# Kernel optimization log

Measured on AMD Instinct MI355X. Metric: run time of the kernel, lower is better.

## Reference

```python
import jax, jax.numpy as jnp
from jax import lax

D_MODEL = 1024
BATCH = 8
SEQ = 2048
DEPTH = 4

D_FF = 2816
N_EVEN = (DEPTH + 1) // 2
N_ODD = DEPTH // 2
N_ADA = 9
EPS = 1e-6
NEG_INF = -1e30
Q_BLOCK = 128

CONV_WIDTH = 512
CONV_TAPS = 3
MLA_HEADS = 8
MLA_NOPE = 64
MLA_ROPE = 32
MLA_V = 64
Q_LORA = 256
KV_LORA = 128
ROPE_THETA = 10000.0
HY_IN = 3 * CONV_WIDTH + Q_LORA + KV_LORA + MLA_ROPE
HY_MIX = CONV_WIDTH + MLA_HEADS * MLA_V
NSA_HEADS = 16
NSA_KV_HEADS = 2
NSA_GROUP = NSA_HEADS // NSA_KV_HEADS
NSA_DK = 64
CMP_BLOCK = 32
CMP_STRIDE = 16
CMP_HID = 128
SLC_BLOCK = 64
N_SEL = 8
WINDOW = 512
FORCE_SCORE = 1e4
NSA_KV_W = 2 * NSA_KV_HEADS * NSA_DK
NSA_IN = NSA_HEADS * NSA_DK + 3 * NSA_KV_W + 3 * NSA_HEADS


def rms_norm(x, g):
    xf = x.astype(jnp.float32)
    y = xf * lax.rsqrt(jnp.mean(xf * xf, axis=-1, keepdims=True) + EPS)
    return (y * g.astype(jnp.float32)).astype(x.dtype)


def modulate(x, g, shift, scale):
    return rms_norm(x, g) * (1 + scale[:, None]) + shift[:, None]


def swiglu(h, w13, w2):
    a, b = jnp.split(h @ w13, 2, axis=-1)
    return (jax.nn.silu(a) * b) @ w2


def masked_softmax(s, mask):
    s = jnp.where(mask, s.astype(jnp.float32), NEG_INF)
    m = jnp.max(s, axis=-1, keepdims=True)
    p = jnp.exp(s - m) * mask
    return p / jnp.maximum(jnp.sum(p, axis=-1, keepdims=True), 1e-20)


def rope_tables(positions):
    half = MLA_ROPE // 2
    inv = ROPE_THETA ** (-jnp.arange(half, dtype=jnp.float32) / half)
    ang = positions.astype(jnp.float32)[..., None] * inv
    return jnp.cos(ang), jnp.sin(ang)


def apply_rope(t, cos, sin):
    half = t.shape[-1] // 2
    t1 = t[..., :half].astype(jnp.float32)
    t2 = t[..., half:].astype(jnp.float32)
    return jnp.concatenate([t1 * cos - t2 * sin, t1 * sin + t2 * cos], axis=-1).astype(t.dtype)


def to_blocks(t, nqb):
    return jnp.moveaxis(t.reshape(t.shape[0], nqb, Q_BLOCK, *t.shape[2:]), 1, 0)


def from_blocks(o):
    o = jnp.moveaxis(o, 0, 1)
    return o.reshape(o.shape[0], o.shape[1] * o.shape[2], *o.shape[3:])


def short_conv(u, conv_w):
    ch = u.shape[-1]
    return lax.conv_general_dilated(
        u, conv_w[:, None, :], window_strides=(1,), padding=((CONV_TAPS - 1, 0),),
        dimension_numbers=('NWC', 'WIO', 'NWC'), feature_group_count=ch)


def mla_attention(q_nope, q_rope, k_nope, k_rope, v):
    S = q_nope.shape[1]
    nqb = S // Q_BLOCK
    scale = (MLA_NOPE + MLA_ROPE) ** -0.5
    kpos = jnp.arange(S)

    def block(args):
        i, qn, qr = args
        s = (jnp.einsum('bqhd,bkhd->bhqk', qn, k_nope)
             + jnp.einsum('bqhd,bkd->bhqk', qr, k_rope)) * scale
        qpos = i * Q_BLOCK + jnp.arange(Q_BLOCK)
        p = masked_softmax(s, kpos[None, :] <= qpos[:, None])
        return jnp.einsum('bhqk,bkhd->bqhd', p.astype(v.dtype), v)

    o = lax.map(block, (jnp.arange(nqb), to_blocks(q_nope, nqb), to_blocks(q_rope, nqb)))
    return from_blocks(o)


def hybrid_conv_mla(h, cos, sin, w_in, conv_w, q_norm, kv_norm, w_uq, w_ukv, w_out):
    B, S, _ = h.shape
    z = h @ w_in
    cw = CONV_WIDTH
    u, gate_c, gate_b, cq, ckv, kr = jnp.split(
        z, [cw, 2 * cw, 3 * cw, 3 * cw + Q_LORA, 3 * cw + Q_LORA + KV_LORA], axis=-1)
    y_conv = gate_b * short_conv(gate_c * u, conv_w)
    q = (rms_norm(cq, q_norm) @ w_uq).reshape(B, S, MLA_HEADS, MLA_NOPE + MLA_ROPE)
    q_nope, q_rope = q[..., :MLA_NOPE], apply_rope(q[..., MLA_NOPE:], cos[:, :, None], sin[:, :, None])
    kv = (rms_norm(ckv, kv_norm) @ w_ukv).reshape(B, S, MLA_HEADS, MLA_NOPE + MLA_V)
    k_nope, v = kv[..., :MLA_NOPE], kv[..., MLA_NOPE:]
    k_rope = apply_rope(kr, cos, sin)
    y_att = mla_attention(q_nope, q_rope, k_nope, k_rope, v).reshape(B, S, MLA_HEADS * MLA_V)
    return jnp.concatenate([y_conv, y_att], axis=-1) @ w_out


def nsa_attention(h, w_in, cmp_pe, cmp_w1, cmp_w2, gate_b, w_out):
    B, S, _ = h.shape
    G, R, DK = NSA_KV_HEADS, NSA_GROUP, NSA_DK
    dt = h.dtype
    z = h @ w_in
    qd = NSA_HEADS * DK
    q, kv_c, kv_s, kv_w, g = jnp.split(
        z, [qd, qd + NSA_KV_W, qd + 2 * NSA_KV_W, qd + 3 * NSA_KV_W], axis=-1)
    q = q.reshape(B, S, G, R, DK)
    gates = jax.nn.sigmoid(g + gate_b).reshape(B, S, G, R, 3)
    kv_c = kv_c.reshape(B, S, 2, G, DK)
    kv_s = kv_s.reshape(B, S, 2, G, DK)
    kv_w = kv_w.reshape(B, S, 2, G, DK)

    nc = (S - CMP_BLOCK) // CMP_STRIDE + 1
    cidx = jnp.arange(nc)[:, None] * CMP_STRIDE + jnp.arange(CMP_BLOCK)[None, :]

    def compress(t, pe, w1, w2):
        blk = t[:, cidx] + pe[:, None, :]
        blk = jnp.moveaxis(blk, 3, 2).reshape(B, nc, G, CMP_BLOCK * DK)
        return jax.nn.silu(blk @ w1) @ w2

    k_cmp = compress(kv_c[:, :, 0], cmp_pe[0], cmp_w1[0], cmp_w2[0])
    v_cmp = compress(kv_c[:, :, 1], cmp_pe[1], cmp_w1[1], cmp_w2[1])
    cmp_end = jnp.arange(nc) * CMP_STRIDE + CMP_BLOCK - 1

    ns = S // SLC_BLOCK
    n_sel = min(N_SEL, ns)
    cs = jnp.arange(nc)[:, None] * CMP_STRIDE
    ss = jnp.arange(ns)[None, :] * SLC_BLOCK
    overlap = jnp.clip(jnp.minimum(cs + CMP_BLOCK, ss + SLC_BLOCK) - jnp.maximum(cs, ss), 0, None)
    agg = overlap.astype(jnp.float32) / CMP_BLOCK
    blk_idx = jnp.arange(ns)
    k_slc = kv_s[:, :, 0].reshape(B, ns, SLC_BLOCK, G, DK).transpose(0, 3, 1, 2, 4)
    v_slc = kv_s[:, :, 1].reshape(B, ns, SLC_BLOCK, G, DK).transpose(0, 3, 1, 2, 4)
    bi = jnp.arange(B)[:, None, None, None]
    gi = jnp.arange(G)[None, :, None, None]

    pad = ((0, 0), (WINDOW, 0), (0, 0), (0, 0))
    k_win = jnp.pad(kv_w[:, :, 0], pad)
    v_win = jnp.pad(kv_w[:, :, 1], pad)
    scale = DK ** -0.5
    nqb = S // Q_BLOCK

    def block(args):
        i, qb, gb = args
        t = i * Q_BLOCK + jnp.arange(Q_BLOCK)
        s_c = jnp.einsum('bqgrd,bngd->bgrqn', qb, k_cmp) * scale
        p_c = masked_softmax(s_c, cmp_end[None, :] <= t[:, None])
        o_c = jnp.einsum('bgrqn,bngd->bqgrd', p_c.astype(dt), v_cmp)
        imp = jnp.einsum('bgrqn,nj->bgqj', p_c, agg)
        cur = t // SLC_BLOCK
        forced = ((blk_idx[None, :] == 0) | (blk_idx[None, :] == cur[:, None])
                  | (blk_idx[None, :] == cur[:, None] - 1))
        causal_blk = blk_idx[None, :] * SLC_BLOCK <= t[:, None]
        imp = jnp.where(forced, FORCE_SCORE, jnp.where(causal_blk, imp, NEG_INF))
        _, sel = lax.top_k(imp, n_sel)
        ks = k_slc[bi, gi, sel].reshape(B, G, Q_BLOCK, n_sel * SLC_BLOCK, DK)
        vs = v_slc[bi, gi, sel].reshape(B, G, Q_BLOCK, n_sel * SLC_BLOCK, DK)
        kpos_s = (sel[..., None] * SLC_BLOCK + jnp.arange(SLC_BLOCK)).reshape(B, G, Q_BLOCK, -1)
        s_s = jnp.einsum('bqgrd,bgqkd->bgrqk', qb, ks) * scale
        p_s = masked_softmax(s_s, kpos_s[:, :, None] <= t[:, None])
        o_s = jnp.einsum('bgrqk,bgqkd->bqgrd', p_s.astype(dt), vs)
        kw = lax.dynamic_slice_in_dim(k_win, i * Q_BLOCK, WINDOW + Q_BLOCK, axis=1)
        vw = lax.dynamic_slice_in_dim(v_win, i * Q_BLOCK, WINDOW + Q_BLOCK, axis=1)
        kpos_w = i * Q_BLOCK - WINDOW + jnp.arange(WINDOW + Q_BLOCK)
        mask_w = ((kpos_w[None, :] <= t[:, None]) & (kpos_w[None, :] > t[:, None] - WINDOW)
                  & (kpos_w[None, :] >= 0))
        s_w = jnp.einsum('bqgrd,bkgd->bgrqk', qb, kw) * scale
        p_w = masked_softmax(s_w, mask_w)
        o_w = jnp.einsum('bgrqk,bkgd->bqgrd', p_w.astype(dt), vw)
        return gb[..., 0:1] * o_c + gb[..., 1:2] * o_s + gb[..., 2:3] * o_w

    o = lax.map(block, (jnp.arange(nqb), to_blocks(q, nqb), to_blocks(gates, nqb)))
    return from_blocks(o).reshape(B, S, NSA_HEADS * DK) @ w_out


def setup_inputs(seed: int = 0) -> dict:
    key = jax.random.key(seed)
    ks = jax.random.split(key, 24)
    nrm = lambda k, shape, s: jax.random.normal(k, shape, jnp.float32) * s
    D = D_MODEL
    return {
        "x": nrm(ks[0], (BATCH, SEQ, D), 1.0),
        "c": nrm(ks[1], (BATCH, D), 1.0),
        "positions": (jnp.arange(SEQ, dtype=jnp.int32)[None, :]
                      + jax.random.randint(ks[2], (BATCH, 1), 0, 1024, dtype=jnp.int32)),
        "ada_w": nrm(ks[3], (DEPTH, D, N_ADA * D), 0.5 * D ** -0.5),
        "ada_b": nrm(ks[4], (DEPTH, N_ADA * D), 0.02),
        "norm_g": 1.0 + nrm(ks[5], (DEPTH, 3, D), 0.02),
        "final_g": 1.0 + nrm(ks[6], (D,), 0.02),
        "ff_w13": nrm(ks[7], (DEPTH, 2, D, 2 * D_FF), D ** -0.5),
        "ff_w2": nrm(ks[8], (DEPTH, 2, D_FF, D), D_FF ** -0.5),
        "hy_w_in": nrm(ks[9], (N_EVEN, D, HY_IN), D ** -0.5),
        "hy_conv_w": nrm(ks[10], (N_EVEN, CONV_TAPS, CONV_WIDTH), CONV_TAPS ** -0.5),
        "hy_q_norm": 1.0 + nrm(ks[11], (N_EVEN, Q_LORA), 0.02),
        "hy_kv_norm": 1.0 + nrm(ks[12], (N_EVEN, KV_LORA), 0.02),
        "hy_w_uq": nrm(ks[13], (N_EVEN, Q_LORA, MLA_HEADS * (MLA_NOPE + MLA_ROPE)), Q_LORA ** -0.5),
        "hy_w_ukv": nrm(ks[14], (N_EVEN, KV_LORA, MLA_HEADS * (MLA_NOPE + MLA_V)), KV_LORA ** -0.5),
        "hy_w_out": nrm(ks[15], (N_EVEN, HY_MIX, D), HY_MIX ** -0.5),
        "nsa_w_in": nrm(ks[16], (N_ODD, D, NSA_IN), D ** -0.5),
        "nsa_cmp_pe": nrm(ks[17], (N_ODD, 2, CMP_BLOCK, NSA_DK), 0.1),
        "nsa_cmp_w1": nrm(ks[18], (N_ODD, 2, CMP_BLOCK * NSA_DK, CMP_HID), (CMP_BLOCK * NSA_DK) ** -0.5),
        "nsa_cmp_w2": nrm(ks[19], (N_ODD, 2, CMP_HID, NSA_DK), CMP_HID ** -0.5),
        "nsa_gate_b": nrm(ks[20], (N_ODD, 3 * NSA_HEADS), 0.1),
        "nsa_w_out": nrm(ks[21], (N_ODD, NSA_HEADS * NSA_DK, D), (NSA_HEADS * NSA_DK) ** -0.5),
    }


def reference(x, c, positions, ada_w, ada_b, norm_g, final_g, ff_w13, ff_w2,
              hy_w_in, hy_conv_w, hy_q_norm, hy_kv_norm, hy_w_uq, hy_w_ukv, hy_w_out,
              nsa_w_in, nsa_cmp_pe, nsa_cmp_w1, nsa_cmp_w2, nsa_gate_b, nsa_w_out):
    cos, sin = rope_tables(positions)
    c_act = jax.nn.silu(c)
    for l in range(DEPTH):
        mod = c_act @ ada_w[l] + ada_b[l]
        sh1, sc1, g1, sh2, sc2, g2, sh3, sc3, g3 = jnp.split(mod, N_ADA, axis=-1)
        h = modulate(x, norm_g[l, 0], sh1, sc1)
        x = x + 0.5 * g1[:, None] * swiglu(h, ff_w13[l, 0], ff_w2[l, 0])
        h = modulate(x, norm_g[l, 1], sh2, sc2)
        m = l // 2
        if l % 2 == 0:
# ... rest of the reference not shown
```

## Files before the change

### kernel.hip

```cpp
#include <hip/hip_runtime.h>
#include <hip/hip_cooperative_groups.h>
#include <cstdio>
#include <cstdint>
namespace cg = cooperative_groups;
namespace pg8 {
#define PG8_LAS __attribute__((address_space(3)))
typedef unsigned short bf16_t;
typedef short bf16x8 __attribute__((ext_vector_type(8)));
typedef float f32x4 __attribute__((ext_vector_type(4)));
typedef unsigned u32x4 __attribute__((ext_vector_type(4)));
constexpr int BM = 256, BK = 64, HALF = 128, HTB = HALF * BK * 2  , STAGE_BYTES = 8 * HTB, NXCD = 8, WGM = 8;

__host__ __device__ __forceinline__ int lds_byte(int r, int c) { const int st = (r >> 4) * 2 + (c >> 5), rr = r & 15, cc = c & 31, ob = rr * 64 + cc * 2; return st * 1024 + (ob ^ (((ob >> 9) & 1) << 5)); }
__host__ __device__ __forceinline__ void stage_rc(int b, int& R, int& C) { const int st = b / 1024, sb = b % 1024, swz = sb ^ (((sb >> 9) & 1) << 5); R = (st >> 1) * 16 + swz / 64; C = (st & 1) * 32 + (swz % 64) / 2; }
__host__ __device__ __forceinline__ int perm32(int rho) { const int n = rho >> 4, i = rho & 15; return 8 * (i >> 2) + 4 * n + (i & 3); }

struct Unit { int pm, pn; };
struct Gemm { const bf16_t* A; const bf16_t* Bt; int M, N, K, lda, ldb; };

struct StaticOrder {
    int nM, nN, nwg, G, c;
    __host__ __device__ void init(int M, int N, int G_, int c_) { nM = M / BM; nN = N / BM; nwg = nM * nN; G = G_; c = c_; }
    __host__ __device__ bool next(int i, Unit& u) const {
        const long L = (long)i * G + c; if (L >= nwg) return false;
// ... 173 lines not shown
constexpr size_t WS_VTS   = WS_KS + al256((size_t)T * 128 * 2);
constexpr size_t WS_KW    = WS_VTS + al256((size_t)T * 128 * 2);
constexpr size_t WS_VTW   = WS_KW + al256((size_t)T * 128 * 2);
constexpr size_t WS_GT    = WS_VTW + al256((size_t)T * 128 * 2);
constexpr size_t WS_CH    = WS_GT + al256((size_t)T * 48 * 4);
constexpr size_t WS_KC    = WS_CH + al256((size_t)16 * 2048 * 128 * 4);
constexpr size_t WS_VTC   = WS_KC + al256((size_t)16 * 128 * 64 * 2);
constexpr size_t WS_YF    = WS_VTC + al256((size_t)16 * 64 * 128 * 2);
constexpr size_t WS_END   = WS_YF + al256((size_t)T * 1024 * 4);

struct Params {
  const float* x; const float* c; const int* positions; const float* ada_w; const float* ada_b; const float* norm_g; const float* final_g;
  const float* ff_w13; const float* ff_w2; const float* hy_w_in; const float* hy_conv_w; const float* hy_q_norm; const float* hy_kv_norm;
  const float* hy_w_uq; const float* hy_w_ukv; const float* hy_w_out; const float* nsa_w_in; const float* nsa_cmp_pe; const float* nsa_cmp_w1;
  const float* nsa_cmp_w2; const float* nsa_gate_b; const float* nsa_w_out; float* out; unsigned char* ws;
};

DI int otid() { int t = threadIdx.x; asm volatile("" : "+v"(t)); return t; }
DI float wave_sum(float v) { v += __shfl_xor(v, 32); v += __shfl_xor(v, 16); v += __shfl_xor(v, 8); v += __shfl_xor(v, 4); v += __shfl_xor(v, 2); v += __shfl_xor(v, 1); return v; }
DI float bf2f(bf16_t h) { return __uint_as_float((unsigned)h << 16); }
DI float bflo(unsigned w) { return __uint_as_float(w << 16); }
DI float bfhi(unsigned w) { return __uint_as_float(w & 0xffff0000u); }
DI float fast_exp2(float x) { return __builtin_amdgcn_exp2f(x); }
DI float sigmoidf_(float x) { return __builtin_amdgcn_rcpf(1.f + __expf(-x)); }
DI float siluf_(float x) { return x * __builtin_amdgcn_rcpf(1.f + __expf(-x)); }
#define MFMA16(a, b, c) __builtin_amdgcn_mfma_f32_16x16x32_bf16((a), (b), (c), 0, 0, 0)

template <int MODE> DI int map_col(int n, int Nsrc) {
  if (MODE == 0) return n < Nsrc ? n : -1;
  if (MODE == 1) return ((n & 255) >> 7) * DFF + (n >> 8) * 128 + (n & 127);
  const int hh = n / 96, jj = n - hh * 96;
  return jj < 64 ? n : hh * 96 + 64 + ((jj - 64) & 1) * 16 + ((jj - 64) >> 1);
}
template <int MODE, int KT, bool VEC> DI void prep_transpose(const float* __restrict__ src, int K, int Nsrc, bf16_t* __restrict__ dst, int Ndst, LAS float* tile, int& rot, int Gp = 0, int bidp = 0) {
  const int G = Gp ? Gp : (int)gridDim.x, tid = otid();
  const int ntk = K / KT, nt = (Ndst >> 6) * ntk;
  int first = (Gp ? bidp : (int)blockIdx.x) - rot; if (first < 0) first += G;
  if (VEC) {
    const int c4 = tid & 15, kr = tid >> 4;
    float4 v[KT / 32];
#define PT_LOAD(tt) do { const int tn_ = (tt) / ntk, tk_ = (tt) - tn_ * ntk; const int sc_ = map_col<MODE>(tn_ * 64 + c4 * 4, Nsrc); \
      _Pragma("unroll") for (int p = 0; p < KT / 32; ++p) v[p] = sc_ >= 0 ? *(const float4*)(src + (size_t)(tk_ * KT + p * 32 + kr) * Nsrc + sc_) : make_float4(0.f, 0.f, 0.f, 0.f); } while (0)
    if (first < nt) PT_LOAD(first);
    for (int t = first; t < nt; t += G) {
      const int tn = t / ntk, tk = t - tn * ntk, n0 = tn * 64, k0 = tk * KT;
#pragma unroll
      for (int p = 0; p < KT / 32; ++p) { LAS float* tp = tile + (p * 32 + kr) * 65 + c4 * 4; tp[0] = v[p].x; tp[1] = v[p].y; tp[2] = v[p].z; tp[3] = v[p].w; }
      __syncthreads();
      if (t + G < nt) PT_LOAD(t + G);
#pragma unroll
      for (int q = 0; q < KT / 64; ++q) {
        const int n = tid >> 3, kc = (tid & 7) + q * 8; float w8[8];
#pragma unroll
        for (int j = 0; j < 8; ++j) w8[j] = tile[(kc * 8 + j) * 65 + n];
        u32x4 w; w.x = cvt_pk_bf16(w8[0], w8[1]); w.y = cvt_pk_bf16(w8[2], w8[3]); w.z = cvt_pk_bf16(w8[4], w8[5]); w.w = cvt_pk_bf16(w8[6], w8[7]);
        *(u32x4*)(dst + (size_t)(n0 + n) * K + k0 + kc * 8) = w;
      }
      __syncthreads();
    }
#undef PT_LOAD
  } else {
  for (int t = first; t < nt; t += G) {
    const int tn = t / ntk, tk = t - tn * ntk, n0 = tn * 64, k0 = tk * KT;
    {
      const int kr = tid >> 6, nn = tid & 63; const int sc = map_col<MODE>(n0 + nn, Nsrc);
      float v[KT / 8];
#pragma unroll
      for (int p = 0; p < KT / 8; ++p) v[p] = sc >= 0 ? src[(size_t)(k0 + p * 8 + kr) * Nsrc + sc] : 0.f;
#pragma unroll
      for (int p = 0; p < KT / 8; ++p) tile[(p * 8 + kr) * 65 + nn] = v[p];
// ... 47 lines not shown
  }
}

DI void prep_misc(const int* __restrict__ positions, const float* __restrict__ cmp_pe, const float* __restrict__ cmp_w1, float* ropec, float* ropes, float* cbias, LAS float* scr) {
  const int tid = otid();
  const double inv_tab[16] = {1.0, 0.5623413251903491, 0.31622776601683794, 0.1778279410038923, 0.1, 0.05623413251903491, 0.03162277660168379, 0.01778279410038923,
                              0.01, 0.005623413251903491, 0.0031622776601683794, 0.0017782794100389228, 0.001, 0.0005623413251903491, 0.00031622776601683794, 0.00017782794100389227};
  for (int idx = blockIdx.x * 512 + tid; idx < T * 16; idx += gridDim.x * 512) {
    const int t = idx >> 4, i = idx & 15;
    double invd = 1.0;
#pragma unroll
    for (int j = 0; j < 16; ++j) if (i == j) invd = inv_tab[j];
    const float ang = (float)positions[t] * (float)invd;
    const double a = (double)ang;
    const double rev = a * 0.15915494309189535;
    const double fr = rev - __builtin_rint(rev);
    const float rr = (float)(fr * 6.283185307179586);
    ropec[idx] = __cosf(rr); ropes[idx] = __sinf(rr);
  }
  for (int item = blockIdx.x; item < 64; item += gridDim.x) {
    const int mk = item >> 4, chunk = item & 15, col = tid & 127, kq = tid >> 7;
    const float* pe = cmp_pe + (size_t)mk * 2048 + chunk * 128 + kq * 32; const float* w1 = cmp_w1 + ((size_t)mk * 2048 + chunk * 128 + kq * 32) * 128 + col;
    float s = 0.f;
#pragma unroll
    for (int k = 0; k < 32; ++k) s += pe[k] * w1[(size_t)k * 128];
    scr[tid] = s; __syncthreads();
    if (tid < 128) cbias[item * 128 + tid] = (scr[tid] + scr[tid + 128]) + (scr[tid + 256] + scr[tid + 384]);
    __syncthreads();
  }
}

template <int MODE> DI void norm_phase(const float* __restrict__ x, const float* __restrict__ g, const float* __restrict__ sh, const float* __restrict__ sc, bf16_t* outb, float* outf) {
  const int lane = otid() & 63, wv = otid() >> 6;
#pragma unroll 2
  for (int row = blockIdx.x * 8 + wv; row < T; row += gridDim.x * 8) {
    const int b = row >> 11;
    const float4* xr = (const float4*)(x + (size_t)row * D);
    float4 v[4]; float ss = 0.f;
#pragma unroll
    for (int i = 0; i < 4; ++i) { v[i] = xr[lane + 64 * i]; ss += v[i].x * v[i].x + v[i].y * v[i].y + v[i].z * v[i].z + v[i].w * v[i].w; }
    ss = wave_sum(ss);
    const float rstd = rsqrtf(ss * (1.f / D) + EPS);
#pragma unroll
    for (int i = 0; i < 4; ++i) {
      const int col = 4 * (lane + 64 * i);
      const float4 gg = *(const float4*)(g + col);
      if (MODE == 0) {
        const float4 s1 = *(const float4*)(sc + (size_t)b * NMOD + col), s0 = *(const float4*)(sh + (size_t)b * NMOD + col);
        const float h0 = v[i].x * rstd * gg.x * (1.f + s1.x) + s0.x, h1 = v[i].y * rstd * gg.y * (1.f + s1.y) + s0.y;
        const float h2 = v[i].z * rstd * gg.z * (1.f + s1.z) + s0.z, h3 = v[i].w * rstd * gg.w * (1.f + s1.w) + s0.w;
        u32x2 w; w.x = cvt_pk_bf16(h0, h1); w.y = cvt_pk_bf16(h2, h3);
        *(u32x2*)(outb + (size_t)row * D + col) = w;
      } else {
        float4 o; o.x = v[i].x * rstd * gg.x; o.y = v[i].y * rstd * gg.y; o.z = v[i].z * rstd * gg.z; o.w = v[i].w * rstd * gg.w;
        *(float4*)(outf + (size_t)row * D + col) = o;
      }
    }
  }
}
using pg8::Unit;
typedef f32x4 AccT[2][2][4][2];

struct EpiSwiglu {
  static constexpr bool PERM = true, AFTER_DRAIN = false;
  bf16_t* U;
  DI void operator()(const AccT& acc, const Unit& u, int wr, int wc, int fr, int fq) const {
    const int row0 = u.pm * 256 + wr * 64 + fr, col0 = u.pn * 128 + wc * 32 + 8 * fq;
#pragma unroll
// ... 163 lines not shown
          } else {
            if (cl < 48) {
              const f32x4 g0 = *(const f32x4*)(gate_b + cl), g1 = *(const f32x4*)(gate_b + cl + 4);
              f32x4 o0, o1;
#pragma unroll
              for (int e = 0; e < 4; ++e) { o0[e] = sigmoidf_(v0[e] + g0[e]); o1[e] = sigmoidf_(v1[e] + g1[e]); }
              *(f32x4*)(GT + (size_t)row * 48 + cl) = o0; *(f32x4*)(GT + (size_t)row * 48 + cl + 4) = o1;
            }
          }
          asm volatile("" ::: "memory");
        }
    }
  }
};

struct EpiCmp {
  static constexpr bool PERM = true, AFTER_DRAIN = false;
  float* CH;
  DI void operator()(const AccT& acc, const Unit& u, int wr, int wc, int fr, int fq) const {
    const int row0 = u.pm * 256 + wr * 64 + fr, col0 = wc * 32 + 8 * fq;
#pragma unroll
    for (int ai = 0; ai < 2; ++ai)
#pragma unroll
      for (int m = 0; m < 4; ++m) {
        float* dst = CH + (size_t)(row0 + ai * 128 + m * 16) * 128 + col0;
        *(f32x4*)dst = acc[ai][0][m][0]; *(f32x4*)(dst + 4) = acc[ai][0][m][1];
        asm volatile("" ::: "memory");
      }
  }
};
DI void mla_prep_phase(const bf16_t* __restrict__ Z, const float* __restrict__ conv_w, const float* __restrict__ qn, const float* __restrict__ kvn,
                       const float* __restrict__ rc, const float* __restrict__ rs, bf16_t* YB, bf16_t* CQ, bf16_t* CKV, bf16_t* Kb) {
  const int lane = otid() & 63, wv = otid() >> 6;
#pragma unroll 2
  for (int t = blockIdx.x * 8 + wv; t < T; t += gridDim.x * 8) {
    const int s = t & (SEQ - 1);
    const bf16_t* zr = Z + (size_t)t * 2048;
    {
      const int c0 = lane * 8;
      float accv[8];
#pragma unroll
      for (int e = 0; e < 8; ++e) accv[e] = 0.f;
#pragma unroll
      for (int j = 0; j < 3; ++j) {
        const int dt = 2 - j;
        if (s - dt >= 0) {
          const bf16_t* zz = zr - (size_t)dt * 2048;
          const u32x4 uu = *(const u32x4*)(zz + c0), gc = *(const u32x4*)(zz + 512 + c0);
          const float4 w0 = *(const float4*)(conv_w + j * 512 + c0), w1 = *(const float4*)(conv_w + j * 512 + c0 + 4);
          accv[0] += w0.x * bflo(uu.x) * bflo(gc.x); accv[1] += w0.y * bfhi(uu.x) * bfhi(gc.x);
          accv[2] += w0.z * bflo(uu.y) * bflo(gc.y); accv[3] += w0.w * bfhi(uu.y) * bfhi(gc.y);
          accv[4] += w1.x * bflo(uu.z) * bflo(gc.z); accv[5] += w1.y * bfhi(uu.z) * bfhi(gc.z);
          accv[6] += w1.z * bflo(uu.w) * bflo(gc.w); accv[7] += w1.w * bfhi(uu.w) * bfhi(gc.w);
        }
      }
      const u32x4 gb = *(const u32x4*)(zr + 1024 + c0);
      u32x4 w;
      w.x = cvt_pk_bf16(accv[0] * bflo(gb.x), accv[1] * bfhi(gb.x)); w.y = cvt_pk_bf16(accv[2] * bflo(gb.y), accv[3] * bfhi(gb.y));
      w.z = cvt_pk_bf16(accv[4] * bflo(gb.z), accv[5] * bfhi(gb.z)); w.w = cvt_pk_bf16(accv[6] * bflo(gb.w), accv[7] * bfhi(gb.w));
      *(u32x4*)(YB + (size_t)t * 1024 + c0) = w;
    }
    {
      const u32x2 q = *(const u32x2*)(zr + 1536 + lane * 4);
      const float a0 = bflo(q.x), a1 = bfhi(q.x), a2 = bflo(q.y), a3 = bfhi(q.y);
      const float ss = wave_sum(a0 * a0 + a1 * a1 + a2 * a2 + a3 * a3);
      const float rstd = rsqrtf(ss * (1.f / 256.f) + EPS);
      const float4 gg = *(const float4*)(qn + lane * 4);
      u32x2 w; w.x = cvt_pk_bf16(a0 * rstd * gg.x, a1 * rstd * gg.y); w.y = cvt_pk_bf16(a2 * rstd * gg.z, a3 * rstd * gg.w);
// ... 489 lines not shown
#undef KS
#undef VTS
#undef KW
#undef VTW
#undef GT
#undef YB
#undef YF

constexpr int P_KL = 0, P_VL = P_KL + 4 * 64 * 72 * 2, P_KC = P_VL + 4 * 64 * VSTR * 2, P_VC = P_KC + 128 * 72 * 2, P_SEL = P_VC + 64 * 136 * 2, P_IMPF = P_SEL + 256, P_END = P_IMPF + 32 * 33 * 4;
static_assert(P_END <= LDS_BYTES - 256, "NSA pair LDS map");
DI void nsa_attn_phase2(unsigned char* ws, LAS unsigned char* lds) {
#define Qb  ((const bf16_t*)(ws + WS_QB))
#define KC  ((const bf16_t*)(ws + WS_KC))
#define VTC ((const bf16_t*)(ws + WS_VTC))
#define KS  ((const bf16_t*)(ws + WS_KS))
#define VTS ((const bf16_t*)(ws + WS_VTS))
#define KW  ((const bf16_t*)(ws + WS_KW))
#define VTW ((const bf16_t*)(ws + WS_VTW))
#define GT  ((const float*)(ws + WS_GT))
#define YB  ((bf16_t*)(ws + WS_YB))
#define YF  ((float*)(ws + WS_YF))
  constexpr int TQ = 32, NTB = SEQ / TQ;
  LAS bf16_t* Kl = (LAS bf16_t*)(lds + P_KL); LAS bf16_t* Vl = (LAS bf16_t*)(lds + P_VL);
  LAS bf16_t* Kc = (LAS bf16_t*)(lds + P_KC); LAS bf16_t* Vc = (LAS bf16_t*)(lds + P_VC);
  LAS float* IMPF = (LAS float*)(lds + P_IMPF); LAS unsigned* SEL = (LAS unsigned*)(lds + P_SEL);
  const int tid = otid(), lane = tid & 63, wv = __builtin_amdgcn_readfirstlane(tid >> 6), G = gridDim.x, c = blockIdx.x;
  const int r = lane & 15, g4 = lane >> 4, tokl = r >> 3, hl = r & 7;
  const bool xl = (G & 15) == 0;
  const int nsl = xl ? (G >> 4) : G, slot = xl ? (c >> 4) : c, nun = xl ? NTB : NTB * 16;
  int last_bg = -1;
  for (int rnd = 0; rnd * nsl < nun; ++rnd) {
    const int v = (rnd & 1) ? (rnd + 1) * nsl - 1 - slot : rnd * nsl + slot;
    if (v >= nun) continue;
    const int tb = (NTB - 1) - (xl ? v : (v >> 4)), bg = xl ? ((c & 7) + 8 * ((c >> 3) & 1)) : (v & 15), b = bg >> 1, g = bg & 1;
    const int t0 = tb * TQ, head = g * 8 + hl;
    if (bg != last_bg) {
      for (int ch = tid; ch < 128 * 8; ch += 512) { const int row = ch >> 3, cc = ch & 7; *(LAS u32x4*)(Kc + row * 72 + cc * 8) = *(const u32x4*)(KC + ((size_t)bg * 128 + row) * 64 + cc * 8); }
      for (int ch = tid; ch < 64 * 16; ch += 512) { const int row = ch >> 4, cc = ch & 15; *(LAS u32x4*)(Vc + row * 136 + cc * 8) = *(const u32x4*)(VTC + ((size_t)bg * 64 + row) * 128 + cc * 8); }
      last_bg = bg; }
    if (tid == 0) SEL[32] = 0u;
    bf16x8 qf[2][1][2]; int tq[2][1];
#pragma unroll
    for (int s = 0; s < 2; ++s) {
      tq[s][0] = t0 + 4 * wv + 2 * s + tokl;
      const size_t tok = (size_t)b * SEQ + tq[s][0];
#pragma unroll
      for (int ks = 0; ks < 2; ++ks) qf[s][0][ks] = *(const bf16x8*)(Qb + tok * 1024 + head * 64 + ks * 32 + g4 * 8);
    }
    __syncthreads();
    {
    const int tlc = otid(); const int r = tlc & 15, g4 = (tlc >> 4) & 3, lane = tlc & 63, tokl = r >> 3, hl = r & 7;
#pragma unroll
    for (int s = 0; s < 2; ++s) {
      f32x4 oc[4];
#pragma unroll
      for (int dt = 0; dt < 4; ++dt) oc[dt] = (f32x4){0.f, 0.f, 0.f, 0.f};
      f32x4 sc[8];
#pragma unroll
      for (int kt = 0; kt < 8; ++kt) {
        sc[kt] = (f32x4){0.f, 0.f, 0.f, 0.f};
#pragma unroll
        for (int ks = 0; ks < 2; ++ks) {
          const bf16x8 kf = *(const LAS bf16x8*)(Kc + (kt * 16 + r) * 72 + ks * 32 + g4 * 8);
          sc[kt] = MFMA16(kf, qf[s][0][ks], sc[kt]);
        }
      }
      float mx = -1e30f;
// ... 165 lines not shown
    }
    __syncthreads();
}

template <class Epi> DI void run_gemm(LAS unsigned char* lds, const bf16_t* A, int lda, const bf16_t* Bt, int M, int N, int K, const Epi& E, int crot = 0, int ldb = 0) {
  if (ldb == 0) ldb = K;
  asm volatile("" : "+s"(K), "+s"(lda), "+s"(N), "+s"(M), "+s"(ldb));
  pg8::Gemm g{A, Bt, M, N, K, lda, ldb};
  pg8::StaticOrder S; S.init(M, N, (int)gridDim.x, (int)((blockIdx.x + gridDim.x - crot) % gridDim.x));
  pg8::gemm_phase<Epi, pg8::StaticOrder, true, true>(lds, g, S, E);
}

#ifndef PHMASK
#define PHMASK 0xffffffffu
#endif
#define PH(k) ((PHMASK >> (k)) & 1u)
#ifndef DBLMASK
#define DBLMASK 0u
#endif
#define REP(k) for (int r_ = 0; r_ < 1 + (int)((DBLMASK >> (k)) & 1u); ++r_)
#ifndef EXTRA_SYNCS
#define EXTRA_SYNCS 0
#endif
typedef const __attribute__((address_space(4))) Params* KP;
DI KP kparams() { KP kp = (KP)__builtin_amdgcn_kernarg_segment_ptr(); asm volatile("" : "+s"(kp)); return kp; }
#define WSP(type, off) ((type*)(kparams()->ws + (off)))
#define MODL(l) (WSP(float, WS_MOD) + (size_t)(l) * NB * NMOD)
#define XB_ST ((volatile LAS unsigned*)(lds + LDS_BYTES - 64))
#ifndef USE_CG_SYNC
#define GSYNC() xcd_barrier(WSP(unsigned, WS_BAR), XB_ST)
#else
#define GSYNC() grid.sync()
#endif

DI void conv_layer(int L, int part, LAS float* tile, int Gp, int bidp) {
  int rot = 0;
  const int i0 = 2 * L, m = L >> 1;
  if (part == 0) {
    prep_transpose<1, 256, true>(kparams()->ff_w13 + (size_t)i0 * D * 2 * DFF, D, 2 * DFF, WSP(bf16_t, WS_WT13) + (size_t)i0 * 2 * DFF * D, 2 * DFF, tile, rot, Gp, bidp);
    prep_transpose<0, 256, true>(kparams()->ff_w2 + (size_t)i0 * DFF * D, DFF, D, WSP(bf16_t, WS_WT2) + (size_t)i0 * D * DFF, D, tile, rot, Gp, bidp);
    prep_transpose<0, 256, true>(kparams()->ff_w2 + (size_t)(i0 + 1) * DFF * D, DFF, D, WSP(bf16_t, WS_WT2) + (size_t)(i0 + 1) * D * DFF, D, tile, rot, Gp, bidp);
  } else {
    prep_transpose<1, 256, true>(kparams()->ff_w13 + (size_t)(i0 + 1) * D * 2 * DFF, D, 2 * DFF, WSP(bf16_t, WS_WT13) + (size_t)(i0 + 1) * 2 * DFF * D, 2 * DFF, tile, rot, Gp, bidp);
    if ((L & 1) == 0) {
      prep_transpose<0, 256, true>(kparams()->hy_w_in + (size_t)m * D * HY_IN, D, HY_IN, WSP(bf16_t, WS_WTHI) + (size_t)m * 2048 * D, 2048, tile, rot, Gp, bidp);
      prep_transpose<2, 256, false>(kparams()->hy_w_uq + (size_t)m * 256 * 768, 256, 768, WSP(bf16_t, WS_WTUQ) + (size_t)m * 768 * 256, 768, tile, rot, Gp, bidp);
      prep_transpose<0, 128, true>(kparams()->hy_w_ukv + (size_t)m * 128 * 1024, 128, 1024, WSP(bf16_t, WS_WTUKV) + (size_t)m * 1024 * 128, 1024, tile, rot, Gp, bidp);
      prep_transpose<0, 256, true>(kparams()->hy_w_out + (size_t)m * D * D, D, D, WSP(bf16_t, WS_WTHO) + (size_t)m * D * D, D, tile, rot, Gp, bidp);
    } else {
      prep_transpose<0, 256, true>(kparams()->nsa_w_in + (size_t)m * D * NSA_IN, D, NSA_IN, WSP(bf16_t, WS_WTNI) + (size_t)m * 2048 * D, 2048, tile, rot, Gp, bidp);
      prep_transpose<0, 256, true>(kparams()->nsa_w_out + (size_t)m * D * D, D, D, WSP(bf16_t, WS_WTNO) + (size_t)m * D * D, D, tile, rot, Gp, bidp);
      for (int kind = 0; kind < 2; ++kind)
        prep_transpose<0, 256, true>(kparams()->nsa_cmp_w1 + (size_t)(m * 2 + kind) * 2048 * 128, 2048, 128, WSP(bf16_t, WS_WTC1) + (size_t)(m * 2 + kind) * 256 * 2048, 256, tile, rot, Gp, bidp);
    }
  }
}
__global__ void __launch_bounds__(512, 2) mega(Params p_unused) {
  extern __shared__ __attribute__((aligned(16))) unsigned char lds_raw[];
  LAS unsigned char* lds = (LAS unsigned char*)lds_raw;
  cg::grid_group grid = cg::this_grid();
  { unsigned* bar0 = WSP(unsigned, WS_BAR);
    if (blockIdx.x == 0) for (int i = threadIdx.x; i < (int)(BAR_BYTES / 4); i += 512) bar0[i] = 0u;
    if (threadIdx.x == 0) { XB_ST[0] = 0u; XB_ST[1] = 0u; } }
  __syncthreads();

  REP(0) if (PH(0)) {
    LAS float* tile = (LAS float*)lds;
    int rot = 0;
    (void)rot;
    conv_layer(0, 0, tile, 0, 0); conv_layer(0, 1, tile, 0, 0);
    prep_adaln(kparams()->c, kparams()->ada_w, kparams()->ada_b, WSP(float, WS_MOD), tile);
    prep_misc(kparams()->positions, kparams()->nsa_cmp_pe, kparams()->nsa_cmp_w1, WSP(float, WS_ROPE), WSP(float, WS_ROPE) + (size_t)T * 16, WSP(float, WS_CBIAS), tile);
  }
  grid.sync();
  { unsigned* bar0 = WSP(unsigned, WS_BAR);
    if (threadIdx.x == 0) (void)xb_add(&bar0[XB_XCNT(xb_xcc_id())], 1u); }

  for (int l = 0; l < NLAYER; ++l) {
    const int mi = l >> 1;
    for (int sub = 0; sub < 3; ++sub) {
      const bool first = (l == 0 && sub == 0);
      REP(1) if (PH(1)) { const float* xin = first ? kparams()->x : WSP(float, WS_X);
        norm_phase<0>(xin, kparams()->norm_g + (size_t)(l * 3 + sub) * D, MODL(l) + (3 * sub) * D, MODL(l) + (3 * sub + 1) * D, WSP(bf16_t, WS_HB), nullptr); }
      GSYNC();
      if (sub != 1) {
        const int f = l * 2 + (sub >> 1);
        REP(2) if (PH(2)) { EpiSwiglu E{WSP(bf16_t, WS_UB)}; run_gemm(lds, WSP(bf16_t, WS_HB), D, WSP(bf16_t, WS_WT13) + (size_t)f * 2 * DFF * D, T, 2 * DFF, D, E);
          if (l + 1 < NLAYER) {
            const int Gn = (int)gridDim.x, extra = (64 * 22) % Gn, cb = (int)blockIdx.x;
            if (extra == 0) conv_layer(l + 1, sub >> 1, (LAS float*)lds, 0, 0);
            else if (cb >= extra) conv_layer(l + 1, sub >> 1, (LAS float*)lds, Gn - extra, cb - extra);
          } }
        GSYNC();
        REP(3) if (PH(3)) { const float* xin = first ? kparams()->x : WSP(float, WS_X);
          EpiResid E{xin, (r_ == (int)((DBLMASK >> 3) & 1u)) ? WSP(float, WS_X) : WSP(float, WS_YF), MODL(l) + (3 * sub + 2) * D, 0.5f}; run_gemm(lds, WSP(bf16_t, WS_UB), DFF, WSP(bf16_t, WS_WT2) + (size_t)f * D * DFF, T, D, DFF, E); }
        GSYNC();
      } else if ((l & 1) == 0) {
        REP(4) if (PH(4)) { EpiPlain E{WSP(bf16_t, WS_Z), 2048}; run_gemm(lds, WSP(bf16_t, WS_HB), D, WSP(bf16_t, WS_WTHI) + (size_t)mi * 2048 * D, T, 2048, D, E); }
        GSYNC();
        REP(5) if (PH(5)) mla_prep_phase(WSP(bf16_t, WS_Z), kparams()->hy_conv_w + (size_t)mi * 3 * 512, kparams()->hy_q_norm + mi * 256, kparams()->hy_kv_norm + mi * 128,
                                  WSP(float, WS_ROPE), WSP(float, WS_ROPE) + (size_t)T * 16, WSP(bf16_t, WS_YB), WSP(bf16_t, WS_CQ), WSP(bf16_t, WS_CKV), WSP(bf16_t, WS_KB));
        GSYNC();
        REP(6) if (PH(6)) { EpiQRope E{WSP(bf16_t, WS_QB), WSP(float, WS_ROPE), WSP(float, WS_ROPE) + (size_t)T * 16, 0.10206207261596575f * LOG2E};
          run_gemm(lds, WSP(bf16_t, WS_CQ), 256, WSP(bf16_t, WS_WTUQ) + (size_t)mi * 768 * 256, T, 768, 256, E); }
        REP(7) if (PH(7)) { EpiMlaKV E{WSP(bf16_t, WS_KB), WSP(bf16_t, WS_VT)}; run_gemm(lds, WSP(bf16_t, WS_CKV), 128, WSP(bf16_t, WS_WTUKV) + (size_t)mi * 1024 * 128, T, 1024, 128, E); }
        GSYNC();
        REP(8) if (PH(8)) mla_attn_phase(WSP(bf16_t, WS_QB), WSP(bf16_t, WS_KB), WSP(bf16_t, WS_VT), WSP(bf16_t, WS_YB), lds);
        GSYNC();
        REP(9) if (PH(9)) { EpiResid E{WSP(float, WS_X), (r_ == (int)((DBLMASK >> 9) & 1u)) ? WSP(float, WS_X) : WSP(float, WS_YF), MODL(l) + 5 * D, 1.0f}; run_gemm(lds, WSP(bf16_t, WS_YB), D, WSP(bf16_t, WS_WTHO) + (size_t)mi * D * D, T, D, D, E); }
        GSYNC();
      } else {
        REP(10) if (PH(10)) { EpiNsaIn E{WSP(bf16_t, WS_QB), WSP(bf16_t, WS_KVC), WSP(bf16_t, WS_KS), WSP(bf16_t, WS_VTS), WSP(bf16_t, WS_KW), WSP(bf16_t, WS_VTW), WSP(float, WS_GT),
                                 kparams()->nsa_gate_b + mi * 48, 0.125f * LOG2E};
          run_gemm(lds, WSP(bf16_t, WS_HB), D, WSP(bf16_t, WS_WTNI) + (size_t)mi * 2048 * D, T, 2048, D, E); }
        GSYNC();
        REP(11) if (PH(11)) for (int kc = 0; kc < 16; ++kc) {
          const int kind = kc >> 3, ch = kc & 7;
          EpiCmp E{WSP(float, WS_CH) + (size_t)kc * 2048 * 128};
          run_gemm(lds, WSP(bf16_t, WS_KVC) + (size_t)kind * T * 128 + ch * 256, 1024, WSP(bf16_t, WS_WTC1) + (size_t)(mi * 2 + kind) * 256 * 2048 + ch * 256, 2048, 256, 256, E, kc * 8, 2048);
        }
        GSYNC();
        REP(12) if (PH(12)) nsa_cmp2_phase(WSP(float, WS_CH), WSP(float, WS_CBIAS) + mi * 2 * 16 * 128, kparams()->nsa_cmp_w2 + (size_t)mi * 2 * 128 * 64, WSP(bf16_t, WS_KC), WSP(bf16_t, WS_VTC), (LAS float*)lds);
        GSYNC();
#ifndef NSA_PAIR
#define NSA_PAIR 1
#endif
        REP(13) if (PH(13)) { if (NSA_PAIR) nsa_attn_phase2(kparams()->ws, lds); else nsa_attn_phase(kparams()->ws, lds); }
        GSYNC();
        REP(14) if (PH(14)) { EpiResid E{WSP(float, WS_X), (r_ == (int)((DBLMASK >> 14) & 1u)) ? WSP(float, WS_X) : WSP(float, WS_YF), MODL(l) + 5 * D, 1.0f}; run_gemm(lds, WSP(bf16_t, WS_YB), D, WSP(bf16_t, WS_WTNO) + (size_t)mi * D * D, T, D, D, E); }
        GSYNC();
      }
    }
  }
  for (int e_ = 0; e_ < EXTRA_SYNCS; ++e_) GSYNC();
  if (PH(15)) norm_phase<1>(WSP(float, WS_X), kparams()->final_g, nullptr, nullptr, nullptr, kparams()->out);
}

extern "C" void kernel_launch(void* const* d_in, const int* in_sizes, int n_in, void* d_out, int out_size, void* d_ws, size_t ws_size, hipStream_t stream) {
  static int grid = 0;
  if (grid == 0) {
    int dev = 0, cus = 0, per_cu = 0;
    if (hipGetDevice(&dev) != hipSuccess || hipDeviceGetAttribute(&cus, hipDeviceAttributeMultiprocessorCount, dev) != hipSuccess) { fprintf(stderr, "device query failed\n"); grid = -1; return; }
    if (hipFuncSetAttribute((const void*)mega, hipFuncAttributeMaxDynamicSharedMemorySize, LDS_BYTES) != hipSuccess) { fprintf(stderr, "hipFuncSetAttribute failed\n"); grid = -1; return; }
    if (hipOccupancyMaxActiveBlocksPerMultiprocessor(&per_cu, (const void*)mega, 512, LDS_BYTES) != hipSuccess || per_cu < 1) { fprintf(stderr, "occupancy query: %d\n", per_cu); }
    (void)hipGetLastError();
    if (ws_size < WS_END) { fprintf(stderr, "workspace too small: %zu < %zu\n", ws_size, (size_t)WS_END); grid = -1; return; }
    grid = cus;
  }
  if (grid < 0) return;
  Params p{};
  p.x = (const float*)d_in[0]; p.c = (const float*)d_in[1]; p.positions = (const int*)d_in[2]; p.ada_w = (const float*)d_in[3]; p.ada_b = (const float*)d_in[4];
  p.norm_g = (const float*)d_in[5]; p.final_g = (const float*)d_in[6]; p.ff_w13 = (const float*)d_in[7]; p.ff_w2 = (const float*)d_in[8]; p.hy_w_in = (const float*)d_in[9];
  p.hy_conv_w = (const float*)d_in[10]; p.hy_q_norm = (const float*)d_in[11]; p.hy_kv_norm = (const float*)d_in[12]; p.hy_w_uq = (const float*)d_in[13];
  p.hy_w_ukv = (const float*)d_in[14]; p.hy_w_out = (const float*)d_in[15]; p.nsa_w_in = (const float*)d_in[16]; p.nsa_cmp_pe = (const float*)d_in[17];
  p.nsa_cmp_w1 = (const float*)d_in[18]; p.nsa_cmp_w2 = (const float*)d_in[19]; p.nsa_gate_b = (const float*)d_in[20]; p.nsa_w_out = (const float*)d_in[21];
  p.out = (float*)d_out; p.ws = (unsigned char*)d_ws;
  void* args[] = {&p};
  hipError_t e = hipLaunchCooperativeKernel((const void*)mega, dim3(grid), dim3(512), args, LDS_BYTES, stream);
  if (e != hipSuccess) fprintf(stderr, "cooperative launch failed: %s (grid %d)\n", hipGetErrorString(e), grid);
}
```

Before: 4.237 ms.

## Move all weight transposes upfront, XCD-aligned row mapping, memset barrier region

The change removes the overlap of next-layer weight conversion with the SwiGLU GEMM phase and converts all layers' weights in the initial prep phase. Norm and MLA-prep row loops are remapped so each XCD handles a contiguous batch of rows, which is meant to improve L2 locality. The NSA batch-group assignment for XCD-local mapping changes, and barrier and workspace zeroing moves to a host-side hipMemsetAsync before launch. Doing all the prep serially adds upfront latency that was previously hidden behind GEMMs, and the added memset runs as a separate operation before the kernel.

```diff
diff --git a/kernel.hip b/kernel.hip
--- a/kernel.hip
+++ b/kernel.hip
@@ -229,10 +229,10 @@
   const int hh = n / 96, jj = n - hh * 96;
   return jj < 64 ? n : hh * 96 + 64 + ((jj - 64) & 1) * 16 + ((jj - 64) >> 1);
 }
-template <int MODE, int KT, bool VEC> DI void prep_transpose(const float* __restrict__ src, int K, int Nsrc, bf16_t* __restrict__ dst, int Ndst, LAS float* tile, int& rot, int Gp = 0, int bidp = 0) {
-  const int G = Gp ? Gp : (int)gridDim.x, tid = otid();
+template <int MODE, int KT, bool VEC> DI void prep_transpose(const float* __restrict__ src, int K, int Nsrc, bf16_t* __restrict__ dst, int Ndst, LAS float* tile, int& rot) {
+  const int G = gridDim.x, tid = otid();
   const int ntk = K / KT, nt = (Ndst >> 6) * ntk;
-  int first = (Gp ? bidp : (int)blockIdx.x) - rot; if (first < 0) first += G;
+  int first = (int)blockIdx.x - rot; if (first < 0) first += G;
   if (VEC) {
     const int c4 = tid & 15, kr = tid >> 4;
     float4 v[KT / 32];
@@ -346,8 +346,10 @@
 
 template <int MODE> DI void norm_phase(const float* __restrict__ x, const float* __restrict__ g, const float* __restrict__ sh, const float* __restrict__ sc, bf16_t* outb, float* outf) {
   const int lane = otid() & 63, wv = otid() >> 6;
+  const int G_ = (int)gridDim.x, c_ = (int)blockIdx.x; const bool xa_ = (G_ & 7) == 0;
+  const int rbeg_ = xa_ ? (c_ & 7) * SEQ + (c_ >> 3) * 8 : c_ * 8, rend_ = xa_ ? (c_ & 7) * SEQ + SEQ : T, rstep_ = xa_ ? (G_ >> 3) * 8 : G_ * 8;
 #pragma unroll 2
-  for (int row = blockIdx.x * 8 + wv; row < T; row += gridDim.x * 8) {
+  for (int row = rbeg_ + wv; row < rend_; row += rstep_) {
     const int b = row >> 11;
     const float4* xr = (const float4*)(x + (size_t)row * D);
     float4 v[4]; float ss = 0.f;
@@ -577,8 +579,10 @@
 DI void mla_prep_phase(const bf16_t* __restrict__ Z, const float* __restrict__ conv_w, const float* __restrict__ qn, const float* __restrict__ kvn,
                        const float* __restrict__ rc, const float* __restrict__ rs, bf16_t* YB, bf16_t* CQ, bf16_t* CKV, bf16_t* Kb) {
   const int lane = otid() & 63, wv = otid() >> 6;
+  const int G_ = (int)gridDim.x, c_ = (int)blockIdx.x; const bool xa_ = (G_ & 7) == 0;
+  const int tbeg_ = xa_ ? (c_ & 7) * SEQ + (c_ >> 3) * 8 : c_ * 8, tend_ = xa_ ? (c_ & 7) * SEQ + SEQ : T, tstep_ = xa_ ? (G_ >> 3) * 8 : G_ * 8;
 #pragma unroll 2
-  for (int t = blockIdx.x * 8 + wv; t < T; t += gridDim.x * 8) {
+  for (int t = tbeg_ + wv; t < tend_; t += tstep_) {
     const int s = t & (SEQ - 1);
     const bf16_t* zr = Z + (size_t)t * 2048;
     {
@@ -1134,7 +1138,7 @@
   for (int rnd = 0; rnd * nsl < nun; ++rnd) {
     const int v = (rnd & 1) ? (rnd + 1) * nsl - 1 - slot : rnd * nsl + slot;
     if (v >= nun) continue;
-    const int tb = (NTB - 1) - (xl ? v : (v >> 4)), bg = xl ? ((c & 7) + 8 * ((c >> 3) & 1)) : (v & 15), b = bg >> 1, g = bg & 1;
+    const int tb = (NTB - 1) - (xl ? v : (v >> 4)), bg = xl ? (2 * (c & 7) + ((c >> 3) & 1)) : (v & 15), b = bg >> 1, g = bg & 1;
     const int t0 = tb * TQ, head = g * 8 + hl;
     if (bg != last_bg) {
       for (int ch = tid; ch < 128 * 8; ch += 512) { const int row = ch >> 3, cc = ch & 7; *(LAS u32x4*)(Kc + row * 72 + cc * 8) = *(const u32x4*)(KC + ((size_t)bg * 128 + row) * 64 + cc * 8); }
@@ -1366,49 +1370,40 @@
 #else
 #define GSYNC() grid.sync()
 #endif
-
-DI void conv_layer(int L, int part, LAS float* tile, int Gp, int bidp) {
-  int rot = 0;
-  const int i0 = 2 * L, m = L >> 1;
-  if (part == 0) {
-    prep_transpose<1, 256, true>(kparams()->ff_w13 + (size_t)i0 * D * 2 * DFF, D, 2 * DFF, WSP(bf16_t, WS_WT13) + (size_t)i0 * 2 * DFF * D, 2 * DFF, tile, rot, Gp, bidp);
-    prep_transpose<0, 256, true>(kparams()->ff_w2 + (size_t)i0 * DFF * D, DFF, D, WSP(bf16_t, WS_WT2) + (size_t)i0 * D * DFF, D, tile, rot, Gp, bidp);
-    prep_transpose<0, 256, true>(kparams()->ff_w2 + (size_t)(i0 + 1) * DFF * D, DFF, D, WSP(bf16_t, WS_WT2) + (size_t)(i0 + 1) * D * DFF, D, tile, rot, Gp, bidp);
-  } else {
-    prep_transpose<1, 256, true>(kparams()->ff_w13 + (size_t)(i0 + 1) * D * 2 * DFF, D, 2 * DFF, WSP(bf16_t, WS_WT13) + (size_t)(i0 + 1) * 2 * DFF * D, 2 * DFF, tile, rot, Gp, bidp);
-    if ((L & 1) == 0) {
-      prep_transpose<0, 256, true>(kparams()->hy_w_in + (size_t)m * D * HY_IN, D, HY_IN, WSP(bf16_t, WS_WTHI) + (size_t)m * 2048 * D, 2048, tile, rot, Gp, bidp);
-      prep_transpose<2, 256, false>(kparams()->hy_w_uq + (size_t)m * 256 * 768, 256, 768, WSP(bf16_t, WS_WTUQ) + (size_t)m * 768 * 256, 768, tile, rot, Gp, bidp);
-      prep_transpose<0, 128, true>(kparams()->hy_w_ukv + (size_t)m * 128 * 1024, 128, 1024, WSP(bf16_t, WS_WTUKV) + (size_t)m * 1024 * 128, 1024, tile, rot, Gp, bidp);
-      prep_transpose<0, 256, true>(kparams()->hy_w_out + (size_t)m * D * D, D, D, WSP(bf16_t, WS_WTHO) + (size_t)m * D * D, D, tile, rot, Gp, bidp);
-    } else {
-      prep_transpose<0, 256, true>(kparams()->nsa_w_in + (size_t)m * D * NSA_IN, D, NSA_IN, WSP(bf16_t, WS_WTNI) + (size_t)m * 2048 * D, 2048, tile, rot, Gp, bidp);
-      prep_transpose<0, 256, true>(kparams()->nsa_w_out + (size_t)m * D * D, D, D, WSP(bf16_t, WS_WTNO) + (size_t)m * D * D, D, tile, rot, Gp, bidp);
-      for (int kind = 0; kind < 2; ++kind)
-        prep_transpose<0, 256, true>(kparams()->nsa_cmp_w1 + (size_t)(m * 2 + kind) * 2048 * 128, 2048, 128, WSP(bf16_t, WS_WTC1) + (size_t)(m * 2 + kind) * 256 * 2048, 256, tile, rot, Gp, bidp);
-    }
-  }
-}
 __global__ void __launch_bounds__(512, 2) mega(Params p_unused) {
   extern __shared__ __attribute__((aligned(16))) unsigned char lds_raw[];
   LAS unsigned char* lds = (LAS unsigned char*)lds_raw;
   cg::grid_group grid = cg::this_grid();
   { unsigned* bar0 = WSP(unsigned, WS_BAR);
-    if (blockIdx.x == 0) for (int i = threadIdx.x; i < (int)(BAR_BYTES / 4); i += 512) bar0[i] = 0u;
-    if (threadIdx.x == 0) { XB_ST[0] = 0u; XB_ST[1] = 0u; } }
+    if (threadIdx.x == 0) { XB_ST[0] = 0u; XB_ST[1] = 0u; (void)xb_add(&bar0[XB_XCNT(xb_xcc_id())], 1u); } }
   __syncthreads();
 
   REP(0) if (PH(0)) {
     LAS float* tile = (LAS float*)lds;
     int rot = 0;
-    (void)rot;
-    conv_layer(0, 0, tile, 0, 0); conv_layer(0, 1, tile, 0, 0);
+#ifndef PREP_REP_T
+#define PREP_REP_T 1
+#endif
+    for (int rt_ = 0; rt_ < PREP_REP_T; ++rt_) {
+    for (int i = 0; i < 8; ++i) {
+      prep_transpose<1, 256, true>(kparams()->ff_w13 + (size_t)i * D * 2 * DFF, D, 2 * DFF, WSP(bf16_t, WS_WT13) + (size_t)i * 2 * DFF * D, 2 * DFF, tile, rot);
+      prep_transpose<0, 256, true>(kparams()->ff_w2 + (size_t)i * DFF * D, DFF, D, WSP(bf16_t, WS_WT2) + (size_t)i * D * DFF, D, tile, rot);
+    }
+    for (int m = 0; m < 2; ++m) {
+      prep_transpose<0, 256, true>(kparams()->hy_w_in + (size_t)m * D * HY_IN, D, HY_IN, WSP(bf16_t, WS_WTHI) + (size_t)m * 2048 * D, 2048, tile, rot);
+      prep_transpose<2, 256, false>(kparams()->hy_w_uq + (size_t)m * 256 * 768, 256, 768, WSP(bf16_t, WS_WTUQ) + (size_t)m * 768 * 256, 768, tile, rot);
+      prep_transpose<0, 128, true>(kparams()->hy_w_ukv + (size_t)m * 128 * 1024, 128, 1024, WSP(bf16_t, WS_WTUKV) + (size_t)m * 1024 * 128, 1024, tile, rot);
+      prep_transpose<0, 256, true>(kparams()->hy_w_out + (size_t)m * D * D, D, D, WSP(bf16_t, WS_WTHO) + (size_t)m * D * D, D, tile, rot);
+      prep_transpose<0, 256, true>(kparams()->nsa_w_in + (size_t)m * D * NSA_IN, D, NSA_IN, WSP(bf16_t, WS_WTNI) + (size_t)m * 2048 * D, 2048, tile, rot);
+      prep_transpose<0, 256, true>(kparams()->nsa_w_out + (size_t)m * D * D, D, D, WSP(bf16_t, WS_WTNO) + (size_t)m * D * D, D, tile, rot);
+      for (int kind = 0; kind < 2; ++kind)
+        prep_transpose<0, 256, true>(kparams()->nsa_cmp_w1 + (size_t)(m * 2 + kind) * 2048 * 128, 2048, 128, WSP(bf16_t, WS_WTC1) + (size_t)(m * 2 + kind) * 256 * 2048, 256, tile, rot);
+    }
+    }
     prep_adaln(kparams()->c, kparams()->ada_w, kparams()->ada_b, WSP(float, WS_MOD), tile);
     prep_misc(kparams()->positions, kparams()->nsa_cmp_pe, kparams()->nsa_cmp_w1, WSP(float, WS_ROPE), WSP(float, WS_ROPE) + (size_t)T * 16, WSP(float, WS_CBIAS), tile);
   }
   grid.sync();
-  { unsigned* bar0 = WSP(unsigned, WS_BAR);
-    if (threadIdx.x == 0) (void)xb_add(&bar0[XB_XCNT(xb_xcc_id())], 1u); }
 
   for (int l = 0; l < NLAYER; ++l) {
     const int mi = l >> 1;
@@ -1419,12 +1414,7 @@
       GSYNC();
       if (sub != 1) {
         const int f = l * 2 + (sub >> 1);
-        REP(2) if (PH(2)) { EpiSwiglu E{WSP(bf16_t, WS_UB)}; run_gemm(lds, WSP(bf16_t, WS_HB), D, WSP(bf16_t, WS_WT13) + (size_t)f * 2 * DFF * D, T, 2 * DFF, D, E);
-          if (l + 1 < NLAYER) {
-            const int Gn = (int)gridDim.x, extra = (64 * 22) % Gn, cb = (int)blockIdx.x;
-            if (extra == 0) conv_layer(l + 1, sub >> 1, (LAS float*)lds, 0, 0);
-            else if (cb >= extra) conv_layer(l + 1, sub >> 1, (LAS float*)lds, Gn - extra, cb - extra);
-          } }
+        REP(2) if (PH(2)) { EpiSwiglu E{WSP(bf16_t, WS_UB)}; run_gemm(lds, WSP(bf16_t, WS_HB), D, WSP(bf16_t, WS_WT13) + (size_t)f * 2 * DFF * D, T, 2 * DFF, D, E); }
         GSYNC();
         REP(3) if (PH(3)) { const float* xin = first ? kparams()->x : WSP(float, WS_X);
           EpiResid E{xin, (r_ == (int)((DBLMASK >> 3) & 1u)) ? WSP(float, WS_X) : WSP(float, WS_YF), MODL(l) + (3 * sub + 2) * D, 0.5f}; run_gemm(lds, WSP(bf16_t, WS_UB), DFF, WSP(bf16_t, WS_WT2) + (size_t)f * D * DFF, T, D, DFF, E); }
@@ -1482,6 +1472,7 @@
     grid = cus;
   }
   if (grid < 0) return;
+  (void)hipMemsetAsync((char*)d_ws + WS_MOD, 0, ZERO_BYTES, stream);
   Params p{};
   p.x = (const float*)d_in[0]; p.c = (const float*)d_in[1]; p.positions = (const int*)d_in[2]; p.ada_w = (const float*)d_in[3]; p.ada_b = (const float*)d_in[4];
   p.norm_g = (const float*)d_in[5]; p.final_g = (const float*)d_in[6]; p.ff_w13 = (const float*)d_in[7]; p.ff_w2 = (const float*)d_in[8]; p.hy_w_in = (const float*)d_in[9];
```

New measurement: 4.167 ms. No clear change (-1.6%).
